# Kernel tuning notes

Hardware: AMD Instinct MI355X
Metric: run time of the kernel (lower is better)

## Reference

```python
import jax
import jax.numpy as jnp
from jax import lax
import numpy as np

D_MODEL = 1024
BATCH = 16
SEQ = 2048
DEPTH = 2

GRID_W = 64
CTX_LEN = 256
HEAD_DIM = 64
N_GROUPS = 4
GROUP_HEADS = D_MODEL // HEAD_DIM // N_GROUPS
GROUP_WIDTH = GROUP_HEADS * HEAD_DIM
MIX_WIDTH = N_GROUPS * GROUP_WIDTH
GQA_KV_HEADS = GROUP_HEADS // 2
KV_WIDTH = GQA_KV_HEADS * HEAD_DIM
MLP_HIDDEN = 4 * D_MODEL
CHUNK = 64
Q_BLOCK = 128
NA_KH = 8
NA_KW = 16
ROPE_THETA = 10000.0
EPS = 1e-6
NEG_BIG = -1e30
FORGET_FLOOR = 1e-20
IN_SPLITS = (
    GROUP_WIDTH, GROUP_WIDTH, GROUP_WIDTH, GROUP_WIDTH, GROUP_WIDTH,
    GROUP_WIDTH, GROUP_WIDTH, GROUP_WIDTH, GROUP_WIDTH, 4 * GROUP_HEADS,
    GROUP_WIDTH, KV_WIDTH, KV_WIDTH,
    GROUP_WIDTH, GROUP_WIDTH, GROUP_WIDTH,
)
IN_WIDTH = sum(IN_SPLITS)
F32 = jnp.float32


def _rmsnorm(t, g):
    tf = t.astype(F32)
    y = tf * lax.rsqrt(jnp.mean(tf * tf, axis=-1, keepdims=True) + EPS)
    return (y * g.astype(F32)).astype(t.dtype)


def _modulate(h, shift, scale):
    return h * (1 + scale) + shift


def _split_in(z):
    idx = [int(o) for o in np.cumsum(IN_SPLITS)[:-1]]
    return jnp.split(z, idx, axis=-1)


def _heads(t, nh):
    b, s, _ = t.shape
    return t.reshape(b, s, nh, -1).transpose(0, 2, 1, 3)


def _merge(t):
    b, h, s, e = t.shape
    return t.transpose(0, 2, 1, 3).reshape(b, s, h * e)


def _to_chunks(t):
    b, h, s, e = t.shape
    return t.reshape(b, h, s // CHUNK, CHUNK, e).transpose(2, 0, 1, 3, 4)


def _from_chunks(t):
    nc, b, h, l, e = t.shape
    return t.transpose(1, 2, 0, 3, 4).reshape(b, h, nc * l, e)


def _axial_rope(n_tokens, dtype):
    t = jnp.arange(n_tokens)
    row = (t // GRID_W).astype(F32)
    col = (t % GRID_W).astype(F32)
    axis_dims = HEAD_DIM // 2
    inv = jnp.power(ROPE_THETA, -2.0 * jnp.arange(axis_dims // 2, dtype=F32) / axis_dims)
    ang = jnp.concatenate([row[:, None] * inv, col[:, None] * inv], axis=-1)
    return jnp.cos(ang).astype(dtype), jnp.sin(ang).astype(dtype)


def _apply_rope(t, cos, sin):
    t2 = t.reshape(*t.shape[:-1], t.shape[-1] // 2, 2)
    t0, t1 = t2[..., 0], t2[..., 1]
    return jnp.stack([t0 * cos - t1 * sin, t0 * sin + t1 * cos], axis=-1).reshape(t.shape)


def _hgrn2_inputs(q, i, f, lb):
    q = _heads(jax.nn.silu(q), GROUP_HEADS).astype(F32) * HEAD_DIM ** -0.5
    v = _heads(i, GROUP_HEADS).astype(F32)
    f = _heads(f, GROUP_HEADS).astype(F32)
    lbh = lb.reshape(GROUP_HEADS, 1, HEAD_DIM).astype(F32)
    forget = lbh + (1 - lbh) * jax.nn.sigmoid(f)
    log_forget = jnp.log(jnp.maximum(forget, FORGET_FLOOR))
    k = (1 - lbh) * jax.nn.sigmoid(-f)
    return (q, k, v, log_forget)


def _hgrn2_scan(inputs, state):
    tri = jnp.tril(jnp.ones((CHUNK, CHUNK), bool))

    def step(s, blk):
        qc, kc, vc, gc = blk
        b = jnp.cumsum(gc, axis=2)
        rel = jnp.where(tri[:, :, None], b[:, :, :, None, :] - b[:, :, None, :, :], NEG_BIG)
        a = jnp.einsum('bhtd,bhsd,bhtsd->bhts', qc, kc, jnp.exp(rel))
        o = jnp.einsum('bhts,bhsv->bhtv', a, vc) + jnp.einsum('bhtd,bhdv->bhtv', qc * jnp.exp(b), s)
        b_end = b[:, :, -1, :]
        s_new = jnp.exp(b_end)[..., None] * s + jnp.einsum(
            'bhsd,bhsv->bhdv', kc * jnp.exp(b_end[:, :, None, :] - b), vc)
        return s_new, o

    s_fin, o = lax.scan(step, state, tuple(_to_chunks(t) for t in inputs))
    return _from_chunks(o), s_fin


def _mlstm_inputs(q, k, v, gates, gate_b):
    b, s, _ = gates.shape
    q = _heads(q, GROUP_HEADS).astype(F32)
    k = _heads(k, GROUP_HEADS).astype(F32) * HEAD_DIM ** -0.5
    v = _heads(v, GROUP_HEADS).astype(F32)
    g = (gates.astype(F32) + gate_b.astype(F32)).reshape(b, s, 4, GROUP_HEADS).transpose(2, 0, 3, 1)[..., None]
    ig_f, ig_b, fg_f, fg_b = g[0], g[1], g[2], g[3]
    return ((q, k, v, ig_f, jax.nn.log_sigmoid(fg_f)), (q, k, v, ig_b, jax.nn.log_sigmoid(fg_b)))


def _mlstm_scan(inputs, state):
    tri = jnp.tril(jnp.ones((CHUNK, CHUNK), bool))

    def step(carry, blk):
        cmat, nvec, m = carry
        qc, kc, vc, igc, lfc = blk
        igc, lfc = igc[..., 0], lfc[..., 0]
        b = jnp.cumsum(lfc, axis=-1)
        a = b + m[..., None]
        dlog = jnp.where(tri, b[..., :, None] - b[..., None, :] + igc[..., None, :], NEG_BIG)
        m_t = jnp.maximum(a, jnp.max(dlog, axis=-1))
        w_in = jnp.exp(a - m_t)
        p = jnp.exp(dlog - m_t[..., None]) * jnp.einsum('bhtd,bhsd->bhts', qc, kc)
        num = w_in[..., None] * jnp.einsum('bhtd,bhdv->bhtv', qc, cmat) + jnp.einsum('bhts,bhsv->bhtv', p, vc)
        den = w_in * jnp.einsum('bhtd,bhd->bht', qc, nvec) + jnp.sum(p, axis=-1)
        h = num / jnp.maximum(jnp.abs(den), jnp.exp(-m_t))[..., None]
        b_end = b[..., -1]
        g_s = b_end[..., None] - b + igc
        m_new = jnp.maximum(b_end + m, jnp.max(g_s, axis=-1))
        w_old = jnp.exp(b_end + m - m_new)
        w_s = jnp.exp(g_s - m_new[..., None])
        c_new = w_old[..., None, None] * cmat + jnp.einsum('bhs,bhsd,bhsv->bhdv', w_s, kc, vc)
        n_new = w_old[..., None] * nvec + jnp.einsum('bhs,bhsd->bhd', w_s, kc)
        return (c_new, n_new, m_new), h

    s_fin, h = lax.scan(step, state, tuple(_to_chunks(t) for t in inputs))
    return _from_chunks(h), s_fin


def _bidir_prefix(scan_fn, init_state, ctx_f, ctx_b, lat_f, lat_b):
    flip = lambda ts: tuple(jnp.flip(t, axis=2) for t in ts)
    oc_f, sc_f = scan_fn(ctx_f, init_state)
    ol_f, _ = scan_fn(lat_f, sc_f)
    oc_b, sc_b = scan_fn(flip(ctx_b), init_state)
    ol_b, _ = scan_fn(flip(lat_b), sc_b)
    return oc_f + jnp.flip(oc_b, axis=2), ol_f + jnp.flip(ol_b, axis=2)


def _gated_head_norm(o, g, gate):
    return _merge(_rmsnorm(o, g)).astype(gate.dtype) * gate


def _gqa_heads(q, k, v, qn_g, kn_g):
    return (_rmsnorm(_heads(q, GROUP_HEADS), qn_g), _rmsnorm(_heads(k, GQA_KV_HEADS), kn_g),
            _heads(v, GQA_KV_HEADS))


def _gqa_latent(q, k, v, k_ctx, v_ctx):
    b, hq, s, d = q.shape
    hkv = k.shape[1]
    kk = jnp.concatenate([k_ctx, k], axis=2)
    vv = jnp.concatenate([v_ctx, v], axis=2)
    qb = q.reshape(b, hkv, hq // hkv, s // Q_BLOCK, Q_BLOCK, d).transpose(3, 0, 1, 2, 4, 5)

    def block(qi):
        sc = jnp.einsum('bkgqd,bksd->bkgqs', qi, kk).astype(F32) * d ** -0.5
        return jnp.einsum('bkgqs,bksd->bkgqd', jax.nn.softmax(sc, axis=-1).astype(vv.dtype), vv)

    o = lax.map(block, qb)
    return o.transpose(1, 2, 3, 0, 4, 5).reshape(b, hq, s, d)


def _dense_attn(q, k, v):
    b, hq, s, d = q.shape
    hkv = k.shape[1]
    qg = q.reshape(b, hkv, hq // hkv, s, d)
    sc = jnp.einsum('bkgqd,bksd->bkgqs', qg, k).astype(F32) * d ** -0.5
    o = jnp.einsum('bkgqs,bksd->bkgqd', jax.nn.softmax(sc, axis=-1).astype(v.dtype), v)
    return o.reshape(b, hq, s, d)


def _neighbourhood_attn(q, k, v, k_ctx, v_ctx, rpb):
    b, h, s, d = q.shape
    rows = s // GRID_W
    kh = min(NA_KH, rows)
    scale = d ** -0.5
    qg = q.reshape(b, h, rows, GRID_W, d)
    kg = k.reshape(b, h, rows, GRID_W, d)
    vg = v.reshape(b, h, rows, GRID_W, d)
    col = jnp.arange(GRID_W)
    cstart = jnp.clip(col - NA_KW // 2, 0, GRID_W - NA_KW)
    col_in = (col[None, :] >= cstart[:, None]) & (col[None, :] < cstart[:, None] + NA_KW)
    col_idx = jnp.clip(col[None, :] - col[:, None], 1 - NA_KW, NA_KW - 1) + NA_KW - 1
    mask = jnp.broadcast_to(col_in[:, None, :], (GRID_W, kh, GRID_W)).reshape(GRID_W, kh * GRID_W)
    rpb_cols = rpb[:, :, col_idx]

    def row_block(r):
        r0 = jnp.clip(r - kh // 2, 0, rows - kh)
        kr = lax.dynamic_slice_in_dim(kg, r0, kh, axis=2).reshape(b, h, kh * GRID_W, d)
        vr = lax.dynamic_slice_in_dim(vg, r0, kh, axis=2).reshape(b, h, kh * GRID_W, d)
        qr = lax.dynamic_index_in_dim(qg, r, axis=2, keepdims=False)
        row_idx = r0 + jnp.arange(kh) - r + NA_KH - 1
        bias = jnp.take(rpb_cols, row_idx, axis=1).transpose(0, 2, 1, 3).reshape(h, GRID_W, kh * GRID_W)
        s_loc = jnp.einsum('bhqd,bhkd->bhqk', qr, kr).astype(F32) * scale + bias.astype(F32)
        s_loc = jnp.where(mask, s_loc, NEG_BIG)
        s_ctx = jnp.einsum('bhqd,bhcd->bhqc', qr, k_ctx).astype(F32) * scale
        p = jax.nn.softmax(jnp.concatenate([s_ctx, s_loc], axis=-1), axis=-1).astype(v.dtype)
        return jnp.einsum('bhqk,bhkd->bhqd', p, jnp.concatenate([v_ctx, vr], axis=2))

    o = lax.map(row_block, jnp.arange(rows))
    return o.transpose(1, 2, 0, 3, 4).reshape(b, h, s, d)


def _sqrelu_mlp(h, w1, w2):
    return jnp.square(jax.nn.relu(h @ w1)) @ w2


def _layer(x, xc, c, c_ctx, w_mod, b_mod, g1, g2, w_in, lb, hgrn_g, mlstm_b, mlstm_g,
           qn_g, kn_g, rpb, w_out, w1, w2, rope, need_ctx):
    dt = x.dtype
    mod = jnp.split((jax.nn.silu(c) @ w_mod + b_mod)[:, None, :], 6, axis=-1)
    modc = jnp.split((jax.nn.silu(c_ctx) @ w_mod + b_mod)[None, None, :], 6, axis=-1)
    zl = _split_in(_modulate(_rmsnorm(x, g1), mod[0], mod[1]) @ w_in)
    zc = _split_in(_modulate(_rmsnorm(xc, g1), modc[0], modc[1]) @ w_in)
    bsz = x.shape[0]

    a_c, a_l = _bidir_prefix(
        _hgrn2_scan, jnp.zeros((bsz, GROUP_HEADS, HEAD_DIM, HEAD_DIM), F32),
        _hgrn2_inputs(zc[0], zc[1], zc[3], lb[0]), _hgrn2_inputs(zc[0], zc[1], zc[4], lb[1]),
        _hgrn2_inputs(zl[0], zl[1], zl[3], lb[0]), _hgrn2_inputs(zl[0], zl[1], zl[4], lb[1]))
    a_l = _gated_head_norm(a_l, hgrn_g, jax.nn.silu(zl[2]))

    m_cf, m_cb = _mlstm_inputs(zc[5], zc[6], zc[7], zc[9], mlstm_b)
# ... rest of the reference not shown
```

## Files before the change

### kernel.hip

```cpp
#include <hip/hip_runtime.h>
#include <hip/hip_cooperative_groups.h>
#include <cstdio>
#include <cstdint>
namespace cg = cooperative_groups;

typedef unsigned short u16;
typedef short bf16x8 __attribute__((ext_vector_type(8)));
typedef float f32x4 __attribute__((ext_vector_type(4)));
typedef float f32x16 __attribute__((ext_vector_type(16)));
typedef unsigned u32x4 __attribute__((ext_vector_type(4)));
typedef unsigned u32x2 __attribute__((ext_vector_type(2)));
#define DI __device__ __forceinline__

#ifndef PHASE_LIMIT
#define PHASE_LIMIT 1000
#endif

constexpr int DM = 1024, NBATCH = 16, SEQ = 2048, CTXL = 256;
constexpr int NLAT = NBATCH * SEQ;
constexpr int NTOK = NLAT + NBATCH * CTXL;
constexpr int ZW = 3584;
constexpr int INW = 3600;
constexpr int HID = 4096;
constexpr int HQ = 0, HI_ = 256, HG = 512, HFF = 768, HFB = 1024, MQ = 1280, MK = 1536, MV = 1792, MO = 2048,
              GQ = 2304, GK = 2560, GV = 2688, NQ = 2816, NK = 3072, NV = 3328;
constexpr float EPSN = 1e-6f;
constexpr float L2E = 1.4426950408889634f;
constexpr int NTHR = 512;
constexpr int LDS_BYTES = 131072;

struct Params {
  const float *x, *c, *ctx, *c_ctx, *w_mod, *b_mod, *g1, *g2, *w_in, *lb_logits, *hgrn_g, *mlstm_b, *mlstm_g,
      *qn_g, *kn_g, *rpb, *w_out, *w1, *w2, *final_g;
  float* out;
  u16 *WinT, *WoutT, *W1T, *W2T;
  float *wg, *modv, *ropec, *ropes, *gates, *xcw;
  u16 *xn, *z, *obuf, *hid;
};

DI unsigned pk_bf16(float a, float b) {
  typedef __bf16 bf2 __attribute__((ext_vector_type(2)));
  typedef float f2 __attribute__((ext_vector_type(2)));
  f2 v = {a, b};
  bf2 r = __builtin_convertvector(v, bf2);
  return __builtin_bit_cast(unsigned, r);
}
DI u16 f2bf(float a) { return (u16)(pk_bf16(a, 0.f) & 0xffffu); }
DI float bf_lo(unsigned u) { return __uint_as_float(u << 16); }
DI float bf_hi(unsigned u) { return __uint_as_float(u & 0xffff0000u); }
DI float bf2f(u16 h) { return __uint_as_float(((unsigned)h) << 16); }
DI f32x16 mfma32(bf16x8 a, bf16x8 b, f32x16 c) { return __builtin_amdgcn_mfma_f32_32x32x16_bf16(a, b, c, 0, 0, 0); }
DI f32x4 mfma16(bf16x8 a, bf16x8 b, f32x4 c) { return __builtin_amdgcn_mfma_f32_16x16x32_bf16(a, b, c, 0, 0, 0); }
DI bf16x8 as_bf16x8(u32x4 v) { return __builtin_bit_cast(bf16x8, v); }
DI float wave_sum(float v) {
#pragma unroll
  for (int o = 32; o > 0; o >>= 1) v += __shfl_xor(v, o);
  return v;
}
DI int opaque_tid() { int t = threadIdx.x; asm volatile("" : "+v"(t)); return t; }
DI float fexp(float x) { return __builtin_amdgcn_exp2f(x * L2E); }
DI float siluf(float x) { return x / (1.f + __expf(-x)); }
DI float sigmf(float x) { return 1.f / (1.f + __expf(-x)); }

namespace gm {
constexpr int BM = 256, BK = 64, HALF = 128, HT = HALF * BK, NXCD = 8, WGM = 8;
DI int lds_byte(int r, int c) {
  int st = (r >> 4) * 2 + (c >> 5), rr = r & 15, cc = c & 31, ob = rr * 64 + cc * 2;
  return st * 1024 + (ob ^ (((ob >> 9) & 1) << 5));
}
DI void stage_rc(int b, int& R, int& C) {
  int st = b / 1024, sb = b % 1024, swz = sb ^ (((sb >> 9) & 1) << 5);
  R = (st >> 1) * 16 + swz / 64;
  C = (st & 1) * 32 + (swz % 64) / 2;
}
}

enum { EPI_IN = 0, EPI_OUT = 1, EPI_MLP1 = 2, EPI_MLP2 = 3 };

template <int EPI>
DI void gemm_epilogue(const Params& p, int layer, f32x4 (&acc)[2][2][4][2], int brow, int bcol, int pn, int wr, int wc,
                      int fr, int fq, char* smem) {
  using namespace gm;
  if (EPI == EPI_IN) {
    u16* Z = p.z;
    const bool latent = brow < NLAT;
    if (pn == 9 || pn == 10) {
      float* xch = (float*)smem;
      float ss[2][4][2];
#pragma unroll
      for (int ai = 0; ai < 2; ++ai)
#pragma unroll
        for (int m = 0; m < 4; ++m)
#pragma unroll
          for (int bj = 0; bj < 2; ++bj) {
            float s = 0.f;
#pragma unroll
            for (int n = 0; n < 2; ++n)
#pragma unroll
              for (int j = 0; j < 4; ++j) s += acc[ai][bj][m][n][j] * acc[ai][bj][m][n][j];
            s += __shfl_xor(s, 16);
            s += __shfl_xor(s, 32);
            ss[ai][m][bj] = s;
          }
      if (fq == 0) {
#pragma unroll
        for (int ai = 0; ai < 2; ++ai)
#pragma unroll
          for (int m = 0; m < 4; ++m)
#pragma unroll
            for (int bj = 0; bj < 2; ++bj) xch[(ai * 128 + wr * 64 + m * 16 + fr) * 8 + bj * 4 + wc] = ss[ai][m][bj];
      }
      __syncthreads();
      const float* gq = (pn == 9 ? p.qn_g : p.kn_g) + layer * 64;
#pragma unroll
      for (int ai = 0; ai < 2; ++ai)
#pragma unroll
        for (int m = 0; m < 4; ++m) {
          __builtin_amdgcn_sched_barrier(0);
          const int rl = ai * 128 + wr * 64 + m * 16 + fr;
          const int row = brow + rl;
          const int spos = row & (SEQ - 1);
#pragma unroll
          for (int bj = 0; bj < 2; ++bj) {
            const bool normed = (pn == 9) || (bj == 0);
            float rs = 1.f;
            if (normed) {
              float tot = ss[ai][m][bj] + xch[rl * 8 + bj * 4 + (wc ^ 1)];
              rs = __builtin_amdgcn_rsqf(tot * (1.f / 64.f) + EPSN);
            }
#pragma unroll
            for (int n = 0; n < 2; ++n) {
              const int cih = (wc & 1) * 32 + n * 16 + fq * 4;
              f32x4 v = acc[ai][bj][m][n];
              if (normed) {
                f32x4 g = *(const f32x4*)(gq + cih);
                v = v * rs * g;
                if (latent) {
                  const float2 cs = *(const float2*)(p.ropec + spos * 32 + (cih >> 1));
                  const float2 sn = *(const float2*)(p.ropes + spos * 32 + (cih >> 1));
                  f32x4 r;
                  r[0] = v[0] * cs.x - v[1] * sn.x;
                  r[1] = v[0] * sn.x + v[1] * cs.x;
                  r[2] = v[2] * cs.y - v[3] * sn.y;
                  r[3] = v[2] * sn.y + v[3] * cs.y;
                  v = r;
                }
                if (pn == 9) v = v * 0.125f;
              }
              u32x2 o;
              o[0] = pk_bf16(v[0], v[1]);
              o[1] = pk_bf16(v[2], v[3]);
              *(u32x2*)(Z + (size_t)row * ZW + bcol + bj * 128 + wc * 32 + n * 16 + fq * 4) = o;
            }
          }
        }
    } else {
      const float sc = (pn == 0 || pn == 6 || pn == 11) ? 0.125f : 1.f;
      const bool dosilu = (pn == 0);
#pragma unroll
      for (int ai = 0; ai < 2; ++ai)
#pragma unroll
        for (int m = 0; m < 4; ++m) {
          __builtin_amdgcn_sched_barrier(0);
          const int row = brow + ai * 128 + wr * 64 + m * 16 + fr;
#pragma unroll
          for (int bj = 0; bj < 2; ++bj)
#pragma unroll
            for (int n = 0; n < 2; ++n) {
              f32x4 v = acc[ai][bj][m][n];
              if (dosilu) {
#pragma unroll
                for (int j = 0; j < 4; ++j) v[j] = siluf(v[j]);
              }
              v = v * sc;
              u32x2 o;
              o[0] = pk_bf16(v[0], v[1]);
              o[1] = pk_bf16(v[2], v[3]);
              *(u32x2*)(Z + (size_t)row * ZW + bcol + bj * 128 + wc * 32 + n * 16 + fq * 4) = o;
            }
        }
// ... 4 lines not shown
#pragma unroll
      for (int m = 0; m < 4; ++m) {
        __builtin_amdgcn_sched_barrier(0);
        const int row = brow + ai * 128 + wr * 64 + m * 16 + fr;
#pragma unroll
        for (int bj = 0; bj < 2; ++bj)
#pragma unroll
          for (int n = 0; n < 2; ++n) {
            f32x4 v = acc[ai][bj][m][n];
#pragma unroll
            for (int j = 0; j < 4; ++j) {
              float r = fmaxf(v[j], 0.f);
              v[j] = r * r;
            }
            u32x2 o;
            o[0] = pk_bf16(v[0], v[1]);
            o[1] = pk_bf16(v[2], v[3]);
            *(u32x2*)(p.hid + (size_t)row * HID + bcol + bj * 128 + wc * 32 + n * 16 + fq * 4) = o;
          }
      }
  } else {
    const bool latent = brow < NLAT;
    const int bidx = latent ? (brow >> 11) : 16;
    const float* gate = p.modv + ((size_t)(layer * 17 + bidx) * 6 + (EPI == EPI_OUT ? 2 : 5)) * DM;
    const float* src;
    float* dst;
    if (latent) {
      dst = p.out + (size_t)brow * DM;
      src = (EPI == EPI_OUT && layer == 0) ? p.x + (size_t)brow * DM : dst;
    } else {
      dst = p.xcw + (size_t)(brow - NLAT) * DM;
      src = (EPI == EPI_OUT && layer == 0) ? p.ctx + (size_t)(brow - NLAT) * DM : dst;
    }
#pragma unroll
    for (int ai = 0; ai < 2; ++ai)
#pragma unroll
      for (int m = 0; m < 4; ++m) {
        __builtin_amdgcn_sched_barrier(0);
        const int rl = ai * 128 + wr * 64 + m * 16 + fr;
#pragma unroll
        for (int bj = 0; bj < 2; ++bj)
#pragma unroll
          for (int n = 0; n < 2; ++n) {
            const int col = bcol + bj * 128 + wc * 32 + n * 16 + fq * 4;
            const f32x4 xv = *(const f32x4*)(src + (size_t)rl * DM + col);
            const f32x4 gv = *(const f32x4*)(gate + col);
            f32x4 o = xv + gv * acc[ai][bj][m][n];
            *(f32x4*)(dst + (size_t)rl * DM + col) = o;
          }
      }
  }
}

#define LAS __attribute__((address_space(3)))
template <int EPI, int K>
__device__ void gemm_phase(const Params& p, int layer, const u16* __restrict__ A, const u16* __restrict__ Bt, int nM, int nN) {
  using namespace gm;
  extern __shared__ __attribute__((aligned(16))) unsigned char shm[];
  LAS unsigned char* lds = (LAS unsigned char*)shm;
  constexpr int HTB = HT * 2;
#define SAo(b, h) (((b) * 2 + (h)) * HTB)
#define SBo(b, h) ((4 + (b) * 2 + (h)) * HTB)
#define STAGE(bufoff, gbase, voff)                                                                   \
  do {                                                                                               \
    _Pragma("unroll") for (int _i = 0; _i < 2; ++_i)                                                 \
      __builtin_amdgcn_global_load_lds((const unsigned*)((const char*)(gbase) + (voff)[_i]),         \
                                       (LAS unsigned*)(lds + (bufoff) + ldsw + _i * 8192), 16, 0, 0); \
  } while (0)
#define LDA(dst, b, h)                                                                               \
  do {                                                                                               \
    _Pragma("unroll") for (int m = 0; m < 4; ++m) _Pragma("unroll") for (int k = 0; k < 2; ++k)      \
      dst[m][k] = *(const LAS bf16x8*)(lds + SAo(b, h) + aoff + m * 2048 + k * 1024);                \
  } while (0)
#define LDB(dst, b, h)                                                                               \
  do {                                                                                               \
    _Pragma("unroll") for (int n = 0; n < 2; ++n) _Pragma("unroll") for (int k = 0; k < 2; ++k)      \
      dst[n][k] = *(const LAS bf16x8*)(lds + SBo(b, h) + boff + n * 2048 + k * 1024);                \
  } while (0)
#define MMA(ai, bj, At_, Bt_)                                                                        \
  do {                                                                                               \
    __builtin_amdgcn_s_setprio(1);                                                                   \
    _Pragma("unroll") for (int m = 0; m < 4; ++m) _Pragma("unroll") for (int n = 0; n < 2; ++n)      \
      _Pragma("unroll") for (int k = 0; k < 2; ++k)                                                  \
        acc[ai][bj][m][n] = __builtin_amdgcn_mfma_f32_16x16x32_bf16(Bt_[n][k], At_[m][k], acc[ai][bj][m][n], 0, 0, 0); \
    __builtin_amdgcn_s_setprio(0);                                                                   \
  } while (0)
#define WAIT_V(n) asm volatile("s_waitcnt vmcnt(" #n ")" ::: "memory")
#define WAIT_L(n) asm volatile("s_waitcnt lgkmcnt(" #n ")" ::: "memory")
#define BAR __builtin_amdgcn_s_barrier()
#define SCHED __builtin_amdgcn_sched_barrier(0)

  const int nwg = nM * nN;
  const int tid = opaque_tid(), wid = __builtin_amdgcn_readfirstlane(tid >> 6), lane = tid & 63, wr = wid >> 2, wc = wid & 3,
            fr = lane & 15, fq = lane >> 4;
  constexpr int nt = K / BK;
  unsigned voff[2];
#pragma unroll
  for (int i = 0; i < 2; ++i) {
    int r_, c_;
    stage_rc(tid * 16 + i * 8192, r_, c_);
    voff[i] = (unsigned)(r_ * K + c_) * 2u;
  }
  const size_t kstep = (size_t)(BK * 2);
  const size_t hstep = (size_t)HALF * K * 2;
  const size_t tstep = 2 * hstep;
  const unsigned ldsw = (unsigned)wid * 1024u;
  const int aoff = lds_byte(wr * 64 + fr, fq * 8), boff = lds_byte(wc * 32 + fr, fq * 8);
// ... 9 lines not shown
    const int pm = fm + ((wgid % nig) % gsz), pn = (wgid % nig) / gsz, brow = pm * BM, bcol = pn * BM;
    const char* cA = (const char*)A + (size_t)pm * tstep;
    const char* cB = (const char*)Bt + (size_t)pn * tstep;

    f32x4 acc[2][2][4][2];
#pragma unroll
    for (int a = 0; a < 2; ++a)
#pragma unroll
      for (int b = 0; b < 2; ++b)
#pragma unroll
        for (int m = 0; m < 4; ++m)
#pragma unroll
          for (int n = 0; n < 2; ++n) acc[a][b][m][n] = (f32x4){0.f, 0.f, 0.f, 0.f};
    bf16x8 At[4][2], B0[2][2], B1[2][2];

    STAGE(SBo(0, 0), cB, voff); STAGE(SAo(0, 0), cA, voff);
    STAGE(SBo(0, 1), cB + hstep, voff); STAGE(SAo(0, 1), cA + hstep, voff);
    if (wr == 1) BAR;
    WAIT_V(4); BAR;
    STAGE(SBo(1, 0), cB + kstep, voff); STAGE(SAo(1, 0), cA + kstep, voff); STAGE(SBo(1, 1), cB + hstep + kstep, voff);
    WAIT_V(6); BAR;
    for (int t = 0; t < nt - 2; t += 2) {
      const char* a1 = cA + (size_t)(t + 1) * kstep;
      const char* a2 = cA + (size_t)(t + 2) * kstep;
      const char* b2 = cB + (size_t)(t + 2) * kstep;
      const char* a3 = a2 + kstep;
      const char* b3 = b2 + kstep;
      LDB(B0, 0, 0); SCHED; LDA(At, 0, 0); STAGE(SAo(1, 1), a1 + hstep, voff);
      WAIT_L(8); BAR; WAIT_L(0); MMA(0, 0, At, B0); BAR; SCHED;
      LDB(B1, 0, 1); STAGE(SBo(0, 0), b2, voff);
      BAR; WAIT_L(0); MMA(0, 1, At, B1); BAR;
      LDA(At, 0, 1); STAGE(SAo(0, 0), a2, voff);
      BAR; WAIT_L(0); MMA(1, 0, At, B0); BAR; SCHED;
      STAGE(SBo(0, 1), b2 + hstep, voff);
      WAIT_V(6); BAR; MMA(1, 1, At, B1); BAR;
      LDB(B0, 1, 0); SCHED; LDA(At, 1, 0); STAGE(SAo(0, 1), a2 + hstep, voff);
      WAIT_L(8); BAR; WAIT_L(0); MMA(0, 0, At, B0); BAR; SCHED;
      LDB(B1, 1, 1); STAGE(SBo(1, 0), b3, voff);
      BAR; WAIT_L(0); MMA(0, 1, At, B1); BAR;
      LDA(At, 1, 1); STAGE(SAo(1, 0), a3, voff);
      BAR; WAIT_L(0); MMA(1, 0, At, B0); BAR; SCHED;
      STAGE(SBo(1, 1), b3 + hstep, voff);
      WAIT_V(6); BAR; MMA(1, 1, At, B1); BAR;
    }
    { LDB(B0, 0, 0); LDA(At, 0, 0); STAGE(SAo(1, 1), cA + (size_t)(nt - 1) * kstep + hstep, voff);
      BAR; WAIT_L(0); MMA(0, 0, At, B0); BAR;
      LDB(B1, 0, 1); BAR; WAIT_L(0); MMA(0, 1, At, B1); BAR;
      LDA(At, 0, 1); WAIT_V(4); BAR; WAIT_L(0); MMA(1, 0, At, B0); MMA(1, 1, At, B1); BAR; }
    { LDB(B0, 1, 0); LDA(At, 1, 0); WAIT_V(2); BAR; WAIT_L(0); MMA(0, 0, At, B0); BAR;
      LDB(B1, 1, 1); WAIT_V(0); BAR; WAIT_L(0); MMA(0, 1, At, B1); BAR;
      LDA(At, 1, 1); BAR; WAIT_L(0); MMA(1, 0, At, B0); MMA(1, 1, At, B1); BAR; }
    if (wr == 0) BAR;
    __syncthreads();
    gemm_epilogue<EPI>(p, layer, acc, brow, bcol, pn, wr, wc, fr, fq, (char*)shm);
    __syncthreads();
  }
#undef SAo
#undef SBo
#undef STAGE
#undef LDA
#undef LDB
#undef MMA
}

__device__ void transpose_tile(const float* __restrict__ src, int ldsrc, int scol0, int k0, u16* __restrict__ dst, int Kd, int drow0, char* smem) {
  float* ts = (float*)smem;
  const int tid = opaque_tid();
  {
    const int kk = tid >> 4, n4 = (tid & 15) * 4;
#pragma unroll
    for (int i = 0; i < 2; ++i) {
      const int k = kk + 32 * i;
      const f32x4 v = *(const f32x4*)(src + (size_t)(k0 + k) * ldsrc + scol0 + n4);
      ts[k * 65 + n4 + 0] = v[0];
      ts[k * 65 + n4 + 1] = v[1];
      ts[k * 65 + n4 + 2] = v[2];
      ts[k * 65 + n4 + 3] = v[3];
    }
  }
  __syncthreads();
  {
    const int n = tid >> 3, k8 = (tid & 7) * 8;
    u32x4 o;
#pragma unroll
    for (int j = 0; j < 4; ++j) o[j] = pk_bf16(ts[(k8 + 2 * j) * 65 + n], ts[(k8 + 2 * j + 1) * 65 + n]);
    *(u32x4*)(dst + (size_t)(drow0 + n) * Kd + k0 + k8) = o;
  }
  __syncthreads();
}

__device__ void mod_job(const Params& p, int job, char* smem) {
  const int l = job / 96, n0 = (job % 96) * 64;
  float* sc = (float*)smem;
  float* red = (float*)(smem + 17 * 1024 * 4);
  const int tid = opaque_tid();
  for (int i = tid; i < 17 * 1024; i += NTHR) {
    const int r = i >> 10, k = i & 1023;
    const float v = (r < 16) ? p.c[r * 1024 + k] : p.c_ctx[k];
    sc[i] = siluf(v);
  }
  __syncthreads();
  const int col = tid & 63, kq = tid >> 6;
  float acc[17];
#pragma unroll
  for (int r = 0; r < 17; ++r) acc[r] = 0.f;
  const float* w = p.w_mod + (size_t)l * 1024 * 6144 + n0 + col;
  for (int k = kq * 128; k < kq * 128 + 128; ++k) {
// ... 13 lines not shown
    p.modv[((size_t)(l * 17 + r) * 6 + (n >> 10)) * DM + (n & 1023)] = s;
  }
  __syncthreads();
}

__device__ void prologue_phase(const Params& p, char* smem) {
  constexpr int NJ_MOD = 192, NJ_TR = 6400, NJ_G = 2, NJ_R = 16;
  for (int job = blockIdx.x; job < NJ_MOD + NJ_TR + NJ_G + NJ_R; job += gridDim.x) {
    if (job < NJ_MOD) {
      mod_job(p, job, smem);
    } else if (job < NJ_MOD + NJ_TR) {
      int j = job - NJ_MOD;
      const int l = j / 3200;
      j %= 3200;
      if (j < 896) {
        const int kt = j / 56, nt = j % 56;
        const int scol = nt * 64 + (nt >= 36 ? 16 : 0);
        transpose_tile(p.w_in + (size_t)l * DM * INW, INW, scol, kt * 64, p.WinT + (size_t)l * ZW * DM, DM, nt * 64, smem);
      } else if (j < 896 + 256) {
        j -= 896;
        const int kt = j / 16, nt = j % 16;
        transpose_tile(p.w_out + (size_t)l * DM * DM, DM, nt * 64, kt * 64, p.WoutT + (size_t)l * DM * DM, DM, nt * 64, smem);
      } else if (j < 896 + 256 + 1024) {
        j -= 896 + 256;
        const int kt = j / 64, nt = j % 64;
        transpose_tile(p.w1 + (size_t)l * DM * HID, HID, nt * 64, kt * 64, p.W1T + (size_t)l * HID * DM, DM, nt * 64, smem);
      } else {
        j -= 896 + 256 + 1024;
        const int kt = j / 16, nt = j % 16;
        transpose_tile(p.w2 + (size_t)l * HID * DM, DM, nt * 64, kt * 64, p.W2T + (size_t)l * DM * HID, HID, nt * 64, smem);
      }
    } else if (job < NJ_MOD + NJ_TR + NJ_G) {
      const int l = job - NJ_MOD - NJ_TR;
      for (int i = threadIdx.x; i < 16 * 1024; i += NTHR) {
        const int n = i & 15, k = i >> 4;
        p.wg[(size_t)(l * 16 + n) * DM + k] = p.w_in[(size_t)l * DM * INW + (size_t)k * INW + 2304 + n];
      }
    } else {
      const int j = job - NJ_MOD - NJ_TR - NJ_G;
      for (int i = threadIdx.x; i < 4096; i += NTHR) {
        const int e = j * 4096 + i;
        const int s = e >> 5, idx = e & 31;
        const int row = s >> 6, col = s & 63;
        const int fi = idx & 15;
        const float inv = powf(10000.f, -2.0f * (float)fi / 32.f);
        const float ang = (idx < 16 ? (float)row : (float)col) * inv;
        p.ropec[e] = cosf(ang);
        p.ropes[e] = sinf(ang);
      }
    }
  }
}

__device__ void norm_phase(const Params& p, int layer, int which, int nrows) {
  const int tid_ = opaque_tid();
  const int lane = tid_ & 63, wid = tid_ >> 6;
  const float* g = (which == 0 ? p.g1 : p.g2) + layer * DM;
  for (int row = blockIdx.x * 8 + wid; row < nrows; row += gridDim.x * 8) {
    const bool latent = row < NLAT;
    const float* src;
    if (which == 0 && layer == 0) src = latent ? p.x + (size_t)row * DM : p.ctx + (size_t)(row - NLAT) * DM;
    else src = latent ? p.out + (size_t)row * DM : p.xcw + (size_t)(row - NLAT) * DM;
    const int bidx = latent ? (row >> 11) : 16;
    const float* shift = p.modv + ((size_t)(layer * 17 + bidx) * 6 + (which == 0 ? 0 : 3)) * DM;
    const float* scale = shift + DM;
    f32x4 v[4];
    float ss = 0.f;
#pragma unroll
    for (int i = 0; i < 4; ++i) {
      v[i] = *(const f32x4*)(src + i * 256 + lane * 4);
      ss += v[i][0] * v[i][0] + v[i][1] * v[i][1] + v[i][2] * v[i][2] + v[i][3] * v[i][3];
    }
    ss = wave_sum(ss);
    const float rs = __builtin_amdgcn_rsqf(ss * (1.f / DM) + EPSN);
#pragma unroll
    for (int i = 0; i < 4; ++i) {
      const int c0 = i * 256 + lane * 4;
      const f32x4 gv = *(const f32x4*)(g + c0), sh = *(const f32x4*)(shift + c0), sc = *(const f32x4*)(scale + c0);
      v[i] = (v[i] * rs * gv) * (sc + 1.f) + sh;
      u32x2 o;
      o[0] = pk_bf16(v[i][0], v[i][1]);
      o[1] = pk_bf16(v[i][2], v[i][3]);
      *(u32x2*)(p.xn + (size_t)row * DM + c0) = o;
    }
    if (which == 0) {
      const float* wgl = p.wg + (size_t)layer * 16 * DM;
      float myg = 0.f;
#pragma unroll 1
      for (int n = 0; n < 16; ++n) {
        float a = 0.f;
#pragma unroll
        for (int i = 0; i < 4; ++i) {
          const f32x4 wv = *(const f32x4*)(wgl + n * DM + i * 256 + lane * 4);
          a += v[i][0] * wv[0] + v[i][1] * wv[1] + v[i][2] * wv[2] + v[i][3] * wv[3];
        }
        a = wave_sum(a);
        if (lane == n) myg = a;
      }
      if (lane < 16) p.gates[(size_t)row * 16 + lane] = myg + p.mlstm_b[layer * 16 + lane];
    }
  }
}

__device__ void final_norm_phase(const Params& p) {
  const int tid_ = opaque_tid();
  const int lane = tid_ & 63, wid = tid_ >> 6;
  for (int row = blockIdx.x * 8 + wid; row < NLAT; row += gridDim.x * 8) {
    float* src = p.out + (size_t)row * DM;
    f32x4 v[4];
    float ss = 0.f;
#pragma unroll
    for (int i = 0; i < 4; ++i) {
      v[i] = *(const f32x4*)(src + i * 256 + lane * 4);
      ss += v[i][0] * v[i][0] + v[i][1] * v[i][1] + v[i][2] * v[i][2] + v[i][3] * v[i][3];
    }
    ss = wave_sum(ss);
    const float rs = __builtin_amdgcn_rsqf(ss * (1.f / DM) + EPSN);
#pragma unroll
    for (int i = 0; i < 4; ++i) {
      const int c0 = i * 256 + lane * 4;
      const f32x4 gv = *(const f32x4*)(p.final_g + c0);
      *(f32x4*)(src + c0) = v[i] * rs * gv;
    }
  }
}

constexpr int KS_STRIDE = 72, VT_STRIDE = 66;
DI bf16x8 ld_frag16(const u16* base) { return *(const bf16x8*)base; }
DI bf16x8 ld_frag4x4(const u16* a, const u16* b) {
  u32x4 r;
  const unsigned* pa = (const unsigned*)a;
  const unsigned* pb = (const unsigned*)b;
  r[0] = pa[0]; r[1] = pa[1]; r[2] = pb[0]; r[3] = pb[1];
  return as_bf16x8(r);
}

__device__ void attn_job(const Params& p, int layer, int kind, int idx, char* smem) {
  u16* Ks = (u16*)smem;
  u16* Vt = (u16*)(smem + 2 * 64 * KS_STRIDE * 2);
  float* rpbs = (float*)(smem + 2 * 64 * KS_STRIDE * 2 + 2 * 64 * VT_STRIDE * 2);
  const int tid = opaque_tid(), lane = tid & 63, w = __builtin_amdgcn_readfirstlane(tid >> 6), tq = lane & 31, hh = lane >> 5;
  int b, qrow0, qcol, ocol, kcol, vcol, nlat = 0, lat0 = 0, r = 0, r0w = 0, R0 = 0, hN = 0;
  if (kind == 0) {
    b = idx >> 5; const int kvh = (idx >> 4) & 1, qt = idx & 15;
    const int head = kvh * 2 + (w >> 2);
    qrow0 = b * SEQ + qt * 128 + (w & 3) * 32; qcol = GQ + head * 64; ocol = 512 + head * 64;
    kcol = GK + kvh * 64; vcol = GV + kvh * 64; nlat = 32; lat0 = b * SEQ;
  } else if (kind == 1) {
    b = idx >> 5; hN = (idx >> 3) & 3; const int rg = idx & 7;
    r = rg * 4 + (w >> 1);
    qrow0 = b * SEQ + r * 64 + (w & 1) * 32; qcol = NQ + hN * 64; ocol = 768 + hN * 64;
    kcol = NK + hN * 64; vcol = NV + hN * 64;
// ... 495 lines not shown
        for (int kk = 0; kk < 2; ++kk) o = mfma16(ld_frag16(CT + (vt * 16 + c) * 72 + 32 * kk + 8 * g), qf[kk], o);
        o = o * win;
#pragma unroll
        for (int kk = 0; kk < 2; ++kk) {
          const u16* vrow = VT + (vt * 16 + c) * 66 + 32 * kk + 4 * g;
          o = mfma16(ld_frag4x4(vrow, vrow + 16), pf[kk], o);
        }
        o = o * hs;
        u32x2 ov;
        ov[0] = pk_bf16(o[0], o[1]);
        ov[1] = pk_bf16(o[2], o[3]);
        *(u32x2*)(ob + (size_t)tok * 256 + h * 64 + vt * 16 + 4 * g) = ov;
      }
    }
    __syncthreads();
    {
      const float wold = scl[0];
      const float mnew = scl[1];
      const int vt = w >> 1, dh = w & 1;
#pragma unroll
      for (int i2 = 0; i2 < 2; ++i2) {
        const int dt = 2 * dh + i2, dcol = dt * 16 + c;
        f32x4 a4 = cst[i2] * wold;
#pragma unroll
        for (int kk = 0; kk < 2; ++kk) {
          const u16* ar = VT + (vt * 16 + c) * 66 + 32 * kk + 8 * g;
          const u16* br = KTw + (dt * 16 + c) * 66 + 32 * kk + 8 * g;
          a4 = mfma16(ld_frag4x4(ar, ar + 4), ld_frag4x4(br, br + 4), a4);
        }
        cst[i2] = a4;
#pragma unroll
        for (int rg = 0; rg < 4; ++rg) CT[(vt * 16 + 4 * g + rg) * 72 + dcol] = f2bf(a4[rg]);
      }
      {
        const int dn = tid >> 3, p8 = tid & 7;
        const unsigned* kr = (const unsigned*)(KTw + dn * 66 + p8 * 8);
        float s = 0.f;
#pragma unroll
        for (int j = 0; j < 4; ++j) s += bf_lo(kr[j]) + bf_hi(kr[j]);
        s += __shfl_xor(s, 1);
        s += __shfl_xor(s, 2);
        s += __shfl_xor(s, 4);
        if (p8 == 0) nvv[dn] = wold * nvv[dn] + s;
      }
      mprev = mnew;
    }
    __syncthreads();
  }
}

__device__ void mixer_phase(const Params& p, int layer, char* smem) {
  const int njobs = 256 + 512 + 512 + (layer == 0 ? 128 : 0);
  for (int job = blockIdx.x; job < njobs; job += gridDim.x) {
    if (job < 128) hgrn_chain(p, layer, job, smem);
    else if (job < 256) mlstm_chain(p, layer, job - 128, smem);
    else if (job < 768) attn_job(p, layer, 0, job - 256, smem);
    else if (job < 1280) attn_job(p, layer, 1, job - 768, smem);
    else if (job < 1344) attn_job(p, layer, 2, job - 1280, smem);
    else attn_job(p, layer, 3, job - 1344, smem);
    __syncthreads();
  }
}

__device__ void combine_phase(const Params& p, int layer, int nrows) {
  const int tid_ = opaque_tid();
  const int lane = tid_ & 63, wid = tid_ >> 6;
  const int mixer = lane >> 5;
  const int col = (lane & 31) * 8;
  const float* gsrc = (mixer == 0 ? p.hgrn_g : p.mlstm_g) + layer * 64 + (col & 63);
  float gv[8];
#pragma unroll
  for (int j = 0; j < 8; ++j) gv[j] = gsrc[j];
  for (int row = blockIdx.x * 8 + wid; row < nrows; row += gridDim.x * 8) {
    const u32x4 a = *(const u32x4*)(p.obuf + ((size_t)(mixer * 2 + 0) * NTOK + row) * 256 + col);
    const u32x4 bq = *(const u32x4*)(p.obuf + ((size_t)(mixer * 2 + 1) * NTOK + row) * 256 + col);
    const u32x4 gz = *(const u32x4*)(p.z + (size_t)row * ZW + (mixer == 0 ? HG : MO) + col);
    float o[8];
    float ss = 0.f;
#pragma unroll
    for (int j = 0; j < 4; ++j) {
      o[2 * j] = bf_lo(a[j]) + bf_lo(bq[j]);
      o[2 * j + 1] = bf_hi(a[j]) + bf_hi(bq[j]);
      ss += o[2 * j] * o[2 * j] + o[2 * j + 1] * o[2 * j + 1];
    }
    ss += __shfl_xor(ss, 1);
    ss += __shfl_xor(ss, 2);
    ss += __shfl_xor(ss, 4);
    const float rs = __builtin_amdgcn_rsqf(ss * (1.f / 64.f) + EPSN);
    u32x4 outv;
#pragma unroll
    for (int j = 0; j < 4; ++j) {
      const float z0 = bf_lo(gz[j]), z1 = bf_hi(gz[j]);
      const float g0 = mixer == 0 ? siluf(z0) : sigmf(z0), g1 = mixer == 0 ? siluf(z1) : sigmf(z1);
      outv[j] = pk_bf16(o[2 * j] * rs * gv[2 * j] * g0, o[2 * j + 1] * rs * gv[2 * j + 1] * g1);
    }
    *(u32x4*)(p.xn + (size_t)row * DM + mixer * 256 + col) = outv;
  }
}

__global__ void __launch_bounds__(NTHR) fwd_megakernel(Params p) {
  extern __shared__ __attribute__((aligned(16))) char smem_raw[];
  cg::grid_group grid = cg::this_grid();
  int ph = 0;
#define SEAM() do { if (++ph >= PHASE_LIMIT) return; grid.sync(); } while (0)
  prologue_phase(p, smem_raw);
  SEAM();
  for (int l = 0; l < 2; ++l) {
    const int nMr = (l == 0) ? 144 : 128;
    const int nrows2 = (l == 0) ? NTOK : NLAT;
    norm_phase(p, l, 0, NTOK);
    SEAM();
    gemm_phase<EPI_IN, 1024>(p, l, p.xn, p.WinT + (size_t)l * ZW * DM, 144, 14);
    SEAM();
    mixer_phase(p, l, smem_raw);
    SEAM();
    combine_phase(p, l, nrows2);
    SEAM();
    gemm_phase<EPI_OUT, 1024>(p, l, p.xn, p.WoutT + (size_t)l * DM * DM, nMr, 4);
    SEAM();
    norm_phase(p, l, 1, nrows2);
    SEAM();
    gemm_phase<EPI_MLP1, 1024>(p, l, p.xn, p.W1T + (size_t)l * HID * DM, nMr, 16);
    SEAM();
    gemm_phase<EPI_MLP2, 4096>(p, l, p.hid, p.W2T + (size_t)l * DM * HID, nMr, 4);
    SEAM();
  }
  final_norm_phase(p);
}

extern "C" void kernel_launch(void* const* d_in, const int* in_sizes, int n_in, void* d_out, int out_size, void* d_ws,
                              size_t ws_size, hipStream_t stream) {
  static int grid_blocks = 0;
  if (!grid_blocks) {
    hipFuncSetAttribute((const void*)fwd_megakernel, hipFuncAttributeMaxDynamicSharedMemorySize, LDS_BYTES);
    int dev = 0, cus = 0, per_cu = 0;
    hipGetDevice(&dev);
    hipDeviceGetAttribute(&cus, hipDeviceAttributeMultiprocessorCount, dev);
    hipOccupancyMaxActiveBlocksPerMultiprocessor(&per_cu, fwd_megakernel, NTHR, LDS_BYTES);
    if (per_cu < 1) per_cu = 1;
    if (per_cu > 1) per_cu = 1;
    grid_blocks = cus * per_cu;
  }
  Params p{};
  const float* const* in = (const float* const*)d_in;
  p.x = in[0]; p.c = in[1]; p.ctx = in[2]; p.c_ctx = in[3]; p.w_mod = in[4]; p.b_mod = in[5]; p.g1 = in[6]; p.g2 = in[7];
  p.w_in = in[8]; p.lb_logits = in[9]; p.hgrn_g = in[10]; p.mlstm_b = in[11]; p.mlstm_g = in[12]; p.qn_g = in[13];
  p.kn_g = in[14]; p.rpb = in[15]; p.w_out = in[16]; p.w1 = in[17]; p.w2 = in[18]; p.final_g = in[19];
  p.out = (float*)d_out;
  char* ws = (char*)d_ws;
  size_t off = 0;
  auto take = [&](size_t bytes) { char* r = ws + off; off += (bytes + 255) & ~(size_t)255; return r; };
  p.WinT = (u16*)take((size_t)2 * ZW * DM * 2);
  p.WoutT = (u16*)take((size_t)2 * DM * DM * 2);
  p.W1T = (u16*)take((size_t)2 * HID * DM * 2);
  p.W2T = (u16*)take((size_t)2 * DM * HID * 2);
  p.wg = (float*)take((size_t)2 * 16 * DM * 4);
  p.modv = (float*)take((size_t)2 * 17 * 6 * DM * 4);
  p.ropec = (float*)take((size_t)SEQ * 32 * 4);
  p.ropes = (float*)take((size_t)SEQ * 32 * 4);
  p.gates = (float*)take((size_t)NTOK * 16 * 4);
  p.xcw = (float*)take((size_t)NBATCH * CTXL * DM * 4);
  p.xn = (u16*)take((size_t)NTOK * DM * 2);
  p.z = (u16*)take((size_t)NTOK * ZW * 2);
  p.obuf = (u16*)take((size_t)4 * NTOK * 256 * 2);
  p.hid = p.z;
  if (off > ws_size) fprintf(stderr, "workspace too small: need %zu have %zu\n", off, ws_size);
  void* args[] = {&p};
  hipError_t e = hipLaunchCooperativeKernel((const void*)fwd_megakernel, dim3(grid_blocks), dim3(NTHR), args, LDS_BYTES, stream);
  if (e != hipSuccess) fprintf(stderr, "cooperative launch failed: %s (grid %d)\n", hipGetErrorString(e), grid_blocks);
}
```

Baseline: 4.084 ms.

## Replace grid.sync with hierarchical per-XCD barrier and restructure norm phase

New measurement: 3.494 ms. 1.17x faster.

```diff
diff --git a/kernel.hip b/kernel.hip
--- a/kernel.hip
+++ b/kernel.hip
@@ -15,6 +15,15 @@
 #ifndef PHASE_LIMIT
 #define PHASE_LIMIT 1000
 #endif
+#define REP_MIXER 1
+#define REP_GIN 1
+#define REP_MLP1 1
+#define REP_PROL 1
+#define REP_NORM 1
+#define REP_COMB 1
+#define REP_CHAIN 1
+#define REP_ATT 1
+#define EXTRA_SYNC 0
 
 constexpr int DM = 1024, NBATCH = 16, SEQ = 2048, CTXL = 256;
 constexpr int NLAT = NBATCH * SEQ;
@@ -27,7 +36,8 @@
 constexpr float EPSN = 1e-6f;
 constexpr float L2E = 1.4426950408889634f;
 constexpr int NTHR = 512;
-constexpr int LDS_BYTES = 131072;
+constexpr int LDS_BYTES = 131072 + 8192 + 16;
+constexpr int XCH_OFF = 131072, ST_OFF = 131072 + 8192;
 
 struct Params {
   const float *x, *c, *ctx, *c_ctx, *w_mod, *b_mod, *g1, *g2, *w_in, *lb_logits, *hgrn_g, *mlstm_b, *mlstm_g,
@@ -36,6 +46,7 @@
   u16 *WinT, *WoutT, *W1T, *W2T;
   float *wg, *modv, *ropec, *ropes, *gates, *xcw;
   u16 *xn, *z, *obuf, *hid;
+  unsigned* bar;
 };
 
 DI unsigned pk_bf16(float a, float b) {
@@ -61,6 +72,68 @@
 DI float fexp(float x) { return __builtin_amdgcn_exp2f(x * L2E); }
 DI float siluf(float x) { return x / (1.f + __expf(-x)); }
 DI float sigmf(float x) { return 1.f / (1.f + __expf(-x)); }
+
+#define XB_TMO      128
+#define XB_XCNT(j)  (256  + 64 * (j))
+#define XB_XSUB(j)  (1280 + 64 * (j))
+#define XB_XGEN(j)  (2304 + 64 * (j))
+#define XB_TOP      3328
+#define XB_TOPGEN   3392
+#define XCD_BAR_WORDS 3456
+#define XB_SPIN_CAP (1u << 20)
+#define LAS __attribute__((address_space(3)))
+DI unsigned xb_ld(unsigned* p) { return __hip_atomic_load(p, __ATOMIC_RELAXED, __HIP_MEMORY_SCOPE_AGENT); }
+DI unsigned xb_add(unsigned* p, unsigned v) { return __hip_atomic_fetch_add(p, v, __ATOMIC_RELAXED, __HIP_MEMORY_SCOPE_AGENT); }
+DI unsigned xb_xcc_id() { return (unsigned)__builtin_amdgcn_s_getreg((3 << 11) | 20) & 0xFu; }
+#define XB_SPIN(cond, bar) do { unsigned _sp = 0; while (cond) { __builtin_amdgcn_s_sleep(1); \
+    if ((++_sp & 255u) == 0u) { if (xb_ld(&(bar)[XB_TMO])) break; if (_sp > XB_SPIN_CAP) { atomicAdd(&(bar)[XB_TMO], 1u); break; } } } } while (0)
+struct XcdBarrier { unsigned* bar; unsigned x; volatile LAS unsigned* st; };
+DI XcdBarrier xcd_barrier_post(unsigned* bar, volatile LAS unsigned* st) {
+  XcdBarrier b; b.bar = bar; b.x = xb_xcc_id(); b.st = st;
+  if (threadIdx.x == 0) (void)xb_add(&bar[XB_XCNT(b.x)], 1u);
+  return b;
+}
+DI void xcd_barrier_complete(unsigned* bar, unsigned x, unsigned& nloc, unsigned& nx) {
+  const unsigned G = gridDim.x * gridDim.y * gridDim.z;
+  unsigned sum, cnt, mine, sp = 0u;
+  for (;;) {
+    sum = 0u; cnt = 0u; mine = 0u;
+#pragma unroll
+    for (unsigned j = 0; j < 16; ++j) { const unsigned c = xb_ld(&bar[XB_XCNT(j)]); sum += c; cnt += (c > 0u) ? 1u : 0u; mine = (j == x) ? c : mine; }
+    if (sum == G) break;
+    __builtin_amdgcn_s_sleep(1);
+    if ((++sp & 255u) == 0u) { if (xb_ld(&bar[XB_TMO])) break; if (sp > XB_SPIN_CAP) { atomicAdd(&bar[XB_TMO], 1u); break; } }
+  }
+  nloc = mine > 0u ? mine : 1u; nx = cnt > 0u ? cnt : 1u;
+}
+DI void xcd_barrier(const XcdBarrier& b) {
+  asm volatile("s_waitcnt vmcnt(0)" ::: "memory");
+  __syncthreads();
+  if (threadIdx.x == 0) {
+    unsigned* bar = b.bar;
+    __builtin_amdgcn_s_waitcnt(0);
+    unsigned nloc = b.st[0], nx = b.st[1];
+    if (nloc == 0u) { xcd_barrier_complete(bar, b.x, nloc, nx); b.st[0] = nloc; b.st[1] = nx; }
+    const unsigned old = xb_add(&bar[XB_XSUB(b.x)], 1u);
+    const unsigned gen = old / nloc;
+    if (old + 1u == (gen + 1u) * nloc) {
+      __builtin_amdgcn_fence(__ATOMIC_RELEASE, "agent");
+      asm volatile("s_waitcnt vmcnt(0)" ::: "memory");
+      const unsigned og = xb_add(&bar[XB_TOP], 1u);
+      const unsigned tg = og / nx;
+      if (og + 1u == (tg + 1u) * nx) xb_add(&bar[XB_TOPGEN], 1u);
+      else XB_SPIN(xb_ld(&bar[XB_TOPGEN]) == tg, bar);
+      __builtin_amdgcn_fence(__ATOMIC_ACQUIRE, "agent");
+      xb_add(&bar[XB_XGEN(b.x)], 1u);
+      asm volatile("s_waitcnt vmcnt(0)" ::: "memory");
+    } else {
+      XB_SPIN(xb_ld(&bar[XB_XGEN(b.x)]) == gen, bar);
+      __builtin_amdgcn_fence(__ATOMIC_ACQUIRE, "agent");
+      asm volatile("s_waitcnt vmcnt(0)" ::: "memory");
+    }
+  }
+  __syncthreads();
+}
 
 namespace gm {
 constexpr int BM = 256, BK = 64, HALF = 128, HT = HALF * BK, NXCD = 8, WGM = 8;
@@ -86,7 +159,6 @@
     const bool latent = brow < NLAT;
     if (pn == 9 || pn == 10) {
       float* xch = (float*)smem;
-      float ss[2][4][2];
 #pragma unroll
       for (int ai = 0; ai < 2; ++ai)
 #pragma unroll
@@ -100,16 +172,8 @@
               for (int j = 0; j < 4; ++j) s += acc[ai][bj][m][n][j] * acc[ai][bj][m][n][j];
             s += __shfl_xor(s, 16);
             s += __shfl_xor(s, 32);
-            ss[ai][m][bj] = s;
+            if (fq == 0) xch[(ai * 128 + wr * 64 + m * 16 + fr) * 8 + bj * 4 + wc] = s;
           }
-      if (fq == 0) {
-#pragma unroll
-        for (int ai = 0; ai < 2; ++ai)
-#pragma unroll
-          for (int m = 0; m < 4; ++m)
-#pragma unroll
-            for (int bj = 0; bj < 2; ++bj) xch[(ai * 128 + wr * 64 + m * 16 + fr) * 8 + bj * 4 + wc] = ss[ai][m][bj];
-      }
       __syncthreads();
       const float* gq = (pn == 9 ? p.qn_g : p.kn_g) + layer * 64;
 #pragma unroll
@@ -125,7 +189,7 @@
             const bool normed = (pn == 9) || (bj == 0);
             float rs = 1.f;
             if (normed) {
-              float tot = ss[ai][m][bj] + xch[rl * 8 + bj * 4 + (wc ^ 1)];
+              float tot = xch[rl * 8 + bj * 4 + wc] + xch[rl * 8 + bj * 4 + (wc ^ 1)];
               rs = __builtin_amdgcn_rsqf(tot * (1.f / 64.f) + EPSN);
             }
 #pragma unroll
@@ -236,7 +300,6 @@
   }
 }
 
-#define LAS __attribute__((address_space(3)))
 template <int EPI, int K>
 __device__ void gemm_phase(const Params& p, int layer, const u16* __restrict__ A, const u16* __restrict__ Bt, int nM, int nN) {
   using namespace gm;
@@ -352,7 +415,10 @@
       LDA(At, 1, 1); BAR; WAIT_L(0); MMA(1, 0, At, B0); MMA(1, 1, At, B1); BAR; }
     if (wr == 0) BAR;
     __syncthreads();
-    gemm_epilogue<EPI>(p, layer, acc, brow, bcol, pn, wr, wc, fr, fq, (char*)shm);
+    {
+      const int tid2 = opaque_tid(), lane2 = tid2 & 63;
+      gemm_epilogue<EPI>(p, layer, acc, brow, bcol, pn, wr, wc, lane2 & 15, lane2 >> 4, (char*)shm);
+    }
     __syncthreads();
   }
 #undef SAo
@@ -472,52 +538,85 @@
   }
 }
 
-__device__ void norm_phase(const Params& p, int layer, int which, int nrows) {
+__device__ void norm_phase(const Params& p, int layer, int which, int nrows, char* smem) {
   const int tid_ = opaque_tid();
   const int lane = tid_ & 63, wid = tid_ >> 6;
   const float* g = (which == 0 ? p.g1 : p.g2) + layer * DM;
-  for (int row = blockIdx.x * 8 + wid; row < nrows; row += gridDim.x * 8) {
-    const bool latent = row < NLAT;
+  float* wgs = (float*)smem;
+  if (which == 0) {
+    const float* wgl = p.wg + (size_t)layer * 16 * DM;
+    for (int i = tid_; i < 16 * DM / 4; i += NTHR) *(f32x4*)(wgs + i * 4) = *(const f32x4*)(wgl + i * 4);
+    __syncthreads();
+  }
+  for (int pr = blockIdx.x * 8 + wid; pr < nrows / 2; pr += gridDim.x * 8) {
+    const int row0 = pr * 2;
+    const bool latent = row0 < NLAT;
     const float* src;
-    if (which == 0 && layer == 0) src = latent ? p.x + (size_t)row * DM : p.ctx + (size_t)(row - NLAT) * DM;
-    else src = latent ? p.out + (size_t)row * DM : p.xcw + (size_t)(row - NLAT) * DM;
-    const int bidx = latent ? (row >> 11) : 16;
+    if (which == 0 && layer == 0) src = latent ? p.x + (size_t)row0 * DM : p.ctx + (size_t)(row0 - NLAT) * DM;
+    else src = latent ? p.out + (size_t)row0 * DM : p.xcw + (size_t)(row0 - NLAT) * DM;
+    const int bidx = latent ? (row0 >> 11) : 16;
     const float* shift = p.modv + ((size_t)(layer * 17 + bidx) * 6 + (which == 0 ? 0 : 3)) * DM;
     const float* scale = shift + DM;
-    f32x4 v[4];
-    float ss = 0.f;
+    f32x4 v[2][4];
+    float ss0 = 0.f, ss1 = 0.f;
 #pragma unroll
     for (int i = 0; i < 4; ++i) {
-      v[i] = *(const f32x4*)(src + i * 256 + lane * 4);
-      ss += v[i][0] * v[i][0] + v[i][1] * v[i][1] + v[i][2] * v[i][2] + v[i][3] * v[i][3];
-    }
-    ss = wave_sum(ss);
-    const float rs = __builtin_amdgcn_rsqf(ss * (1.f / DM) + EPSN);
+      v[0][i] = *(const f32x4*)(src + i * 256 + lane * 4);
+      v[1][i] = *(const f32x4*)(src + DM + i * 256 + lane * 4);
+    }
+#pragma unroll
+    for (int i = 0; i < 4; ++i) {
+      ss0 += v[0][i][0] * v[0][i][0] + v[0][i][1] * v[0][i][1] + v[0][i][2] * v[0][i][2] + v[0][i][3] * v[0][i][3];
+      ss1 += v[1][i][0] * v[1][i][0] + v[1][i][1] * v[1][i][1] + v[1][i][2] * v[1][i][2] + v[1][i][3] * v[1][i][3];
+    }
+#pragma unroll
+    for (int o = 32; o > 0; o >>= 1) { ss0 += __shfl_xor(ss0, o); ss1 += __shfl_xor(ss1, o); }
+    const float rs0 = __builtin_amdgcn_rsqf(ss0 * (1.f / DM) + EPSN), rs1 = __builtin_amdgcn_rsqf(ss1 * (1.f / DM) + EPSN);
 #pragma unroll
     for (int i = 0; i < 4; ++i) {
       const int c0 = i * 256 + lane * 4;
-      const f32x4 gv = *(const f32x4*)(g + c0), sh = *(const f32x4*)(shift + c0), sc = *(const f32x4*)(scale + c0);
-      v[i] = (v[i] * rs * gv) * (sc + 1.f) + sh;
+      const f32x4 gv = *(const f32x4*)(g + c0), sh = *(const f32x4*)(shift + c0), sc = *(const f32x4*)(scale + c0) + 1.f;
+      v[0][i] = (v[0][i] * rs0 * gv) * sc + sh;
+      v[1][i] = (v[1][i] * rs1 * gv) * sc + sh;
       u32x2 o;
-      o[0] = pk_bf16(v[i][0], v[i][1]);
-      o[1] = pk_bf16(v[i][2], v[i][3]);
-      *(u32x2*)(p.xn + (size_t)row * DM + c0) = o;
+      o[0] = pk_bf16(v[0][i][0], v[0][i][1]);
+      o[1] = pk_bf16(v[0][i][2], v[0][i][3]);
+      *(u32x2*)(p.xn + (size_t)row0 * DM + c0) = o;
+      o[0] = pk_bf16(v[1][i][0], v[1][i][1]);
+      o[1] = pk_bf16(v[1][i][2], v[1][i][3]);
+      *(u32x2*)(p.xn + (size_t)(row0 + 1) * DM + c0) = o;
     }
     if (which == 0) {
-      const float* wgl = p.wg + (size_t)layer * 16 * DM;
-      float myg = 0.f;
-#pragma unroll 1
+      float a32[32];
+#pragma unroll
       for (int n = 0; n < 16; ++n) {
-        float a = 0.f;
+        float a0 = 0.f, a1 = 0.f;
 #pragma unroll
         for (int i = 0; i < 4; ++i) {
-          const f32x4 wv = *(const f32x4*)(wgl + n * DM + i * 256 + lane * 4);
-          a += v[i][0] * wv[0] + v[i][1] * wv[1] + v[i][2] * wv[2] + v[i][3] * wv[3];
-        }
-        a = wave_sum(a);
-        if (lane == n) myg = a;
-      }
-      if (lane < 16) p.gates[(size_t)row * 16 + lane] = myg + p.mlstm_b[layer * 16 + lane];
+          const f32x4 wv = *(const f32x4*)(wgs + n * DM + i * 256 + lane * 4);
+          a0 += v[0][i][0] * wv[0] + v[0][i][1] * wv[1] + v[0][i][2] * wv[2] + v[0][i][3] * wv[3];
+          a1 += v[1][i][0] * wv[0] + v[1][i][1] * wv[1] + v[1][i][2] * wv[2] + v[1][i][3] * wv[3];
+        }
+        a32[n] = a0;
+        a32[16 + n] = a1;
+        if ((n & 1) == 1) __builtin_amdgcn_sched_barrier(0);
+      }
+#pragma unroll
+      for (int half = 16; half >= 1; half >>= 1) {
+        const int mask = half * 2;
+        const bool up = (lane & mask) != 0;
+#pragma unroll
+        for (int i = 0; i < half; ++i) {
+          const float send = up ? a32[i] : a32[i + half];
+          const float keep = up ? a32[i + half] : a32[i];
+          a32[i] = keep + __shfl_xor(send, mask);
+        }
+      }
+      const float tot = a32[0] + __shfl_xor(a32[0], 1);
+      if ((lane & 1) == 0) {
+        const int gi = (lane >> 1) & 15;
+        p.gates[(size_t)(row0 + (lane >> 5)) * 16 + gi] = tot + p.mlstm_b[layer * 16 + gi];
+      }
     }
   }
 }
@@ -1119,12 +1218,21 @@
 __device__ void mixer_phase(const Params& p, int layer, char* smem) {
   const int njobs = 256 + 512 + 512 + (layer == 0 ? 128 : 0);
   for (int job = blockIdx.x; job < njobs; job += gridDim.x) {
-    if (job < 128) hgrn_chain(p, layer, job, smem);
-    else if (job < 256) mlstm_chain(p, layer, job - 128, smem);
-    else if (job < 768) attn_job(p, layer, 0, job - 256, smem);
-    else if (job < 1280) attn_job(p, layer, 1, job - 768, smem);
-    else if (job < 1344) attn_job(p, layer, 2, job - 1280, smem);
-    else attn_job(p, layer, 3, job - 1344, smem);
+    if (job < 256) {
+      for (int rep = 0; rep < REP_CHAIN; ++rep) {
+        if (job < 128) hgrn_chain(p, layer, job, smem);
+        else mlstm_chain(p, layer, job - 128, smem);
+        __syncthreads();
+      }
+    } else {
+      for (int rep = 0; rep < REP_ATT; ++rep) {
+        if (job < 768) attn_job(p, layer, 0, job - 256, smem);
+        else if (job < 1280) attn_job(p, layer, 1, job - 768, smem);
+        else if (job < 1344) attn_job(p, layer, 2, job - 1280, smem);
+        else attn_job(p, layer, 3, job - 1344, smem);
+        __syncthreads();
+      }
+    }
     __syncthreads();
   }
 }
@@ -1168,30 +1276,28 @@
 __global__ void __launch_bounds__(NTHR) fwd_megakernel(Params p) {
   extern __shared__ __attribute__((aligned(16))) char smem_raw[];
   cg::grid_group grid = cg::this_grid();
-  int ph = 0;
-#define SEAM() do { if (++ph >= PHASE_LIMIT) return; grid.sync(); } while (0)
+  volatile LAS unsigned* xst = (volatile LAS unsigned*)(smem_raw + ST_OFF);
+  if (threadIdx.x == 0) { xst[0] = 0u; xst[1] = 0u; }
+  __syncthreads();
+  const XcdBarrier xb = xcd_barrier_post(p.bar, xst);
+#define SEAM() xcd_barrier(xb)
   prologue_phase(p, smem_raw);
-  SEAM();
+  grid.sync();
   for (int l = 0; l < 2; ++l) {
     const int nMr = (l == 0) ? 144 : 128;
     const int nrows2 = (l == 0) ? NTOK : NLAT;
-    norm_phase(p, l, 0, NTOK);
-    SEAM();
-    gemm_phase<EPI_IN, 1024>(p, l, p.xn, p.WinT + (size_t)l * ZW * DM, 144, 14);
-    SEAM();
-    mixer_phase(p, l, smem_raw);
-    SEAM();
-    combine_phase(p, l, nrows2);
-    SEAM();
+    for (int rep = 0; rep < REP_NORM; ++rep) { norm_phase(p, l, 0, NTOK, smem_raw); SEAM(); }
+    for (int rep = 0; rep < REP_GIN; ++rep) { gemm_phase<EPI_IN, 1024>(p, l, p.xn, p.WinT + (size_t)l * ZW * DM, 144, 14); SEAM(); }
+    for (int rep = 0; rep < REP_MIXER; ++rep) { mixer_phase(p, l, smem_raw); SEAM(); }
+    for (int rep = 0; rep < REP_COMB; ++rep) { combine_phase(p, l, nrows2); SEAM(); }
     gemm_phase<EPI_OUT, 1024>(p, l, p.xn, p.WoutT + (size_t)l * DM * DM, nMr, 4);
     SEAM();
-    norm_phase(p, l, 1, nrows2);
-    SEAM();
-    gemm_phase<EPI_MLP1, 1024>(p, l, p.xn, p.W1T + (size_t)l * HID * DM, nMr, 16);
-    SEAM();
+    for (int rep = 0; rep < REP_NORM; ++rep) { norm_phase(p, l, 1, nrows2, smem_raw); SEAM(); }
+    for (int rep = 0; rep < REP_MLP1; ++rep) { gemm_phase<EPI_MLP1, 1024>(p, l, p.xn, p.W1T + (size_t)l * HID * DM, nMr, 16); SEAM(); }
     gemm_phase<EPI_MLP2, 4096>(p, l, p.hid, p.W2T + (size_t)l * DM * HID, nMr, 4);
     SEAM();
   }
+  for (int e = 0; e < EXTRA_SYNC; ++e) SEAM();
   final_norm_phase(p);
 }
 
@@ -1231,7 +1337,9 @@
   p.z = (u16*)take((size_t)NTOK * ZW * 2);
   p.obuf = (u16*)take((size_t)4 * NTOK * 256 * 2);
   p.hid = p.z;
+  p.bar = (unsigned*)take((size_t)XCD_BAR_WORDS * 4);
   if (off > ws_size) fprintf(stderr, "workspace too small: need %zu have %zu\n", off, ws_size);
+  (void)hipMemsetAsync(p.bar, 0, (size_t)XCD_BAR_WORDS * 4, stream);
   void* args[] = {&p};
   hipError_t e = hipLaunchCooperativeKernel((const void*)fwd_megakernel, dim3(grid_blocks), dim3(NTHR), args, LDS_BYTES, stream);
   if (e != hipSuccess) fprintf(stderr, "cooperative launch failed: %s (grid %d)\n", hipGetErrorString(e), grid_blocks);
```
